# Performance work log

Measured on AMD Instinct MI355X. Metric: run time of the kernel, lower is better.

## Reference

```python
"""Hybrid bidirectional encoder trunk: 4 layers of parallel head groups (Hymba-style).

Each layer is one gated mixer sub-layer over the residual stream:
  h = RMSNorm(x)
  [f_in | q | k | v | gate] = h @ W_in        (one combined input projection)
  Fourier group : Re(DFT2 over (positions, group channels)) per channel group -> per-group linear map
  Diff-attn group: two softmax maps per head, (A1 - lambda*A2) @ V, QK-norm + partial rotary, sub-RMSNorm
  y = concat([fourier_out, attn_out]) * silu(gate)
  x = x + y @ W_out
16 learned meta tokens are prepended before layer 0 and dropped at the end.

Inputs:
  x            (BATCH, SEQ, D_MODEL)
  meta_tokens  (N_META, D_MODEL)
  norm_gain    (DEPTH, D_MODEL)
  w_in         (DEPTH, D_MODEL, IN_WIDTH)
  w_fourier    (DEPTH, N_FOURIER_GROUPS, FOURIER_GROUP_DIM, FOURIER_GROUP_DIM)
  q_norm_gain, k_norm_gain, lambda_q1, lambda_k1, lambda_q2, lambda_k2  (DEPTH, HEAD_DIM)
  subln_gain   (DEPTH, V_HEAD_DIM)
  w_out        (DEPTH, MIX_WIDTH, D_MODEL)
Output: (BATCH, SEQ, D_MODEL)
"""
import math
import jax, jax.numpy as jnp
from jax import lax

D_MODEL = 1024
BATCH = 8
SEQ = 4096
DEPTH = 4

MIX_WIDTH = D_MODEL
FOURIER_WIDTH = MIX_WIDTH // 2
ATTN_WIDTH = MIX_WIDTH - FOURIER_WIDTH
N_FOURIER_GROUPS = 4
FOURIER_GROUP_DIM = FOURIER_WIDTH // N_FOURIER_GROUPS
N_ATTN_HEADS = 4
HEAD_DIM = ATTN_WIDTH // (2 * N_ATTN_HEADS)
V_HEAD_DIM = 2 * HEAD_DIM
QK_WIDTH = N_ATTN_HEADS * 2 * HEAD_DIM
V_WIDTH = N_ATTN_HEADS * V_HEAD_DIM
IN_WIDTH = FOURIER_WIDTH + 2 * QK_WIDTH + V_WIDTH + MIX_WIDTH
ROT_DIM = HEAD_DIM // 4
ROPE_THETA = 500000.0
N_META = 16
Q_BLOCK = 128
NORM_EPS = 1e-6


def rms_norm(x, g, eps=NORM_EPS):
    xf = x.astype(jnp.float32)
    y = xf * lax.rsqrt(jnp.mean(xf * xf, axis=-1, keepdims=True) + eps)
    return y.astype(x.dtype) * g


def rope_tables(length):
    inv_freq = ROPE_THETA ** (-jnp.arange(0, ROT_DIM, 2, dtype=jnp.float32) / ROT_DIM)
    pos = jnp.arange(length, dtype=jnp.float32)
    ang = pos[:, None] * inv_freq[None, :]
    return jnp.cos(ang), jnp.sin(ang)


def apply_partial_rotary(x, cos, sin):
    xr = x[..., :ROT_DIM].astype(jnp.float32)
    half = ROT_DIM // 2
    x1, x2 = xr[..., :half], xr[..., half:]
    c = cos[None, :, None, None, :]
    s = sin[None, :, None, None, :]
    rot = jnp.concatenate([x1 * c - x2 * s, x2 * c + x1 * s], axis=-1)
    return jnp.concatenate([rot.astype(x.dtype), x[..., ROT_DIM:]], axis=-1)


def fourier_mixer(f_in, w_f):
    b, l, _ = f_in.shape
    u = f_in.reshape(b, l, N_FOURIER_GROUPS, FOURIER_GROUP_DIM).astype(jnp.float32)
    f = jnp.fft.fft2(u, axes=(1, 3), norm="ortho").real.astype(f_in.dtype)
    out = jnp.einsum('blgc,gce->blge', f, w_f)
    return out.reshape(b, l, FOURIER_WIDTH)


def diff_attention(q, k, v, lam):
    b, l = q.shape[0], q.shape[1]
    seq = l - N_META
    scale = HEAD_DIM ** -0.5
    vf = v.astype(jnp.float32)
    lam_f = lam.astype(jnp.float32)

    def attend(qb):
        s = jnp.einsum('bqhcd,bkhcd->bhcqk', qb, k).astype(jnp.float32) * scale
        p = jax.nn.softmax(s, axis=-1)
        a = p[:, :, 0] - lam_f * p[:, :, 1]
        o = jnp.einsum('bhqk,bkhd->bqhd', a, vf)
        return o.astype(v.dtype)

    o_meta = attend(q[:, :N_META])
    nb = seq // Q_BLOCK
    q_real = q[:, N_META:].reshape(b, nb, Q_BLOCK, N_ATTN_HEADS, 2, HEAD_DIM)
    o_real = lax.map(attend, jnp.moveaxis(q_real, 1, 0))
    o_real = jnp.moveaxis(o_real, 0, 1).reshape(b, seq, N_ATTN_HEADS, V_HEAD_DIM)
    return jnp.concatenate([o_meta, o_real], axis=1)


def setup_inputs(seed: int = 0) -> dict:
    key = jax.random.key(seed)
    ks = jax.random.split(key, 16)
    f32 = jnp.float32
    x = jax.random.normal(ks[0], (BATCH, SEQ, D_MODEL), f32)
    meta_tokens = jax.random.normal(ks[1], (N_META, D_MODEL), f32)
    norm_gain = 1.0 + 0.02 * jax.random.normal(ks[2], (DEPTH, D_MODEL), f32)
    w_in = jax.random.normal(ks[3], (DEPTH, D_MODEL, IN_WIDTH), f32) * D_MODEL ** -0.5
    w_fourier = jax.random.normal(ks[4], (DEPTH, N_FOURIER_GROUPS, FOURIER_GROUP_DIM, FOURIER_GROUP_DIM), f32) * FOURIER_GROUP_DIM ** -0.5
    q_norm_gain = 1.0 + 0.02 * jax.random.normal(ks[5], (DEPTH, HEAD_DIM), f32)
    k_norm_gain = 1.0 + 0.02 * jax.random.normal(ks[6], (DEPTH, HEAD_DIM), f32)
    lambda_q1 = 0.1 * jax.random.normal(ks[7], (DEPTH, HEAD_DIM), f32)
    lambda_k1 = 0.1 * jax.random.normal(ks[8], (DEPTH, HEAD_DIM), f32)
    lambda_q2 = 0.1 * jax.random.normal(ks[9], (DEPTH, HEAD_DIM), f32)
    lambda_k2 = 0.1 * jax.random.normal(ks[10], (DEPTH, HEAD_DIM), f32)
    subln_gain = 1.0 + 0.02 * jax.random.normal(ks[11], (DEPTH, V_HEAD_DIM), f32)
    w_out = jax.random.normal(ks[12], (DEPTH, MIX_WIDTH, D_MODEL), f32) * MIX_WIDTH ** -0.5
    return {"x": x, "meta_tokens": meta_tokens, "norm_gain": norm_gain, "w_in": w_in,
            "w_fourier": w_fourier, "q_norm_gain": q_norm_gain, "k_norm_gain": k_norm_gain,
            "lambda_q1": lambda_q1, "lambda_k1": lambda_k1, "lambda_q2": lambda_q2,
            "lambda_k2": lambda_k2, "subln_gain": subln_gain, "w_out": w_out}


def reference(x, meta_tokens, norm_gain, w_in, w_fourier, q_norm_gain, k_norm_gain,
              lambda_q1, lambda_k1, lambda_q2, lambda_k2, subln_gain, w_out):
    b = x.shape[0]
    meta = jnp.broadcast_to(meta_tokens[None].astype(x.dtype), (b, N_META, D_MODEL))
    h_res = jnp.concatenate([meta, x], axis=1)
    l = h_res.shape[1]
    cos, sin = rope_tables(l)
    splits = [FOURIER_WIDTH, FOURIER_WIDTH + QK_WIDTH, FOURIER_WIDTH + 2 * QK_WIDTH,
              FOURIER_WIDTH + 2 * QK_WIDTH + V_WIDTH]

    for li in range(DEPTH):
        lambda_init = 0.8 - 0.6 * math.exp(-0.3 * li)
        h = rms_norm(h_res, norm_gain[li])
        proj = h @ w_in[li]
        f_in, q, k, v, gate = jnp.split(proj, splits, axis=-1)

        f_out = fourier_mixer(f_in, w_fourier[li])

        q = q.reshape(b, l, N_ATTN_HEADS, 2, HEAD_DIM)
        k = k.reshape(b, l, N_ATTN_HEADS, 2, HEAD_DIM)
        v = v.reshape(b, l, N_ATTN_HEADS, V_HEAD_DIM)
        q = apply_partial_rotary(rms_norm(q, q_norm_gain[li]), cos, sin)
        k = apply_partial_rotary(rms_norm(k, k_norm_gain[li]), cos, sin)
        lam = (jnp.exp(jnp.sum(lambda_q1[li].astype(jnp.float32) * lambda_k1[li].astype(jnp.float32)))
               - jnp.exp(jnp.sum(lambda_q2[li].astype(jnp.float32) * lambda_k2[li].astype(jnp.float32)))
               + lambda_init)
        o = diff_attention(q, k, v, lam)
        o = rms_norm(o, subln_gain[li]) * (1.0 - lambda_init)
        a_out = o.reshape(b, l, V_WIDTH)

        y = jnp.concatenate([f_out, a_out], axis=-1) * jax.nn.silu(gate)
        h_res = h_res + y @ w_out[li]

    return h_res[:, N_META:]
```

## Files before the change

kernel.hip:

```cpp
#include <hip/hip_runtime.h>
#include <hip/hip_bf16.h>
#include <hip/hip_cooperative_groups.h>
#include <cstdio>
#include <cstdint>
namespace cg = cooperative_groups;

#ifndef MULTI_LAUNCH
#define MULTI_LAUNCH 0
#endif

typedef unsigned short u16;
using bf16x8 = __attribute__((ext_vector_type(8))) short;
using s16x4  = __attribute__((ext_vector_type(4))) short;
using f32x4  = __attribute__((ext_vector_type(4))) float;
using f32x16 = __attribute__((ext_vector_type(16))) float;
using u32x4  = __attribute__((ext_vector_type(4))) unsigned;
using u32x2  = __attribute__((ext_vector_type(2))) unsigned;

constexpr int NB = 8, SEQ = 4096, NMETA = 16, L = 4112, DM = 1024, DEPTH = 4;
constexpr int R = NB * L;
constexpr int RP = 33024;
constexpr int INW = 3072;
constexpr int NH = 4;
constexpr int LP = 4224;
// ... 302 lines not shown
    __builtin_amdgcn_global_load_lds((const unsigned*)((const char*)(gbase) + (voff)[_i]), (PG8_LAS unsigned*)(lds + (bufoff) + ldsw + _i * 8192), 16, 0, 0); } while (0)
#define PG8_LDA(dst, b, h) do { _Pragma("unroll") for (int m = 0; m < 4; ++m) _Pragma("unroll") for (int k = 0; k < 2; ++k) dst[m][k] = *(const PG8_LAS bf16x8*)(lds + PG8_SA(b, h) + aoff + m * 2048 + k * 1024); } while (0)
#define PG8_LDB(dst, b, h) do { _Pragma("unroll") for (int n = 0; n < 2; ++n) _Pragma("unroll") for (int k = 0; k < 2; ++k) dst[n][k] = *(const PG8_LAS bf16x8*)(lds + PG8_SB(b, h) + boff + n * 2048 + k * 1024); } while (0)
#define PG8_MMA(ai, bj, At, Bt) do { __builtin_amdgcn_s_setprio(1); _Pragma("unroll") for (int m = 0; m < 4; ++m) _Pragma("unroll") for (int n = 0; n < 2; ++n) _Pragma("unroll") for (int k = 0; k < 2; ++k) \
    acc[ai][bj][m][n] = __builtin_amdgcn_mfma_f32_16x16x32_bf16(Bt[n][k], At[m][k], acc[ai][bj][m][n], 0, 0, 0); __builtin_amdgcn_s_setprio(0); } while (0)
#define PG8_WAIT_V(n) asm volatile("s_waitcnt vmcnt(" #n ")" ::: "memory")
#define PG8_WAIT_L(n) asm volatile("s_waitcnt lgkmcnt(" #n ")" ::: "memory")
#define PG8_BAR __builtin_amdgcn_s_barrier()
#define PG8_SCHED __builtin_amdgcn_sched_barrier(0)
  Unit cur, nxt; int ui = 0;
  if (!S.next(0, cur)) return;
  f32x4 acc[2][2][4][2];
#pragma unroll
  for (int a = 0; a < 2; ++a)
#pragma unroll
    for (int b = 0; b < 2; ++b)
#pragma unroll
      for (int m = 0; m < 4; ++m)
#pragma unroll
        for (int n = 0; n < 2; ++n) acc[a][b][m][n] = (f32x4){0.f, 0.f, 0.f, 0.f};
  bf16x8 At[4][2], B0[2][2], B1[2][2];
  const char* cA = (const char*)g.A + (size_t)cur.pm * tstep; const char* cB = (const char*)g.Bt + (size_t)cur.pn * tstep;
  S.a_ready(cur);
  PG8_STAGE(PG8_SB(0, 0), cB, voffB); PG8_STAGE(PG8_SA(0, 0), cA, voffA); PG8_STAGE(PG8_SB(0, 1), cB + hstep, voffB); PG8_STAGE(PG8_SA(0, 1), cA + hstep, voffA);
  if (wr == 1) PG8_BAR;
  PG8_WAIT_V(4); PG8_BAR;
  PG8_STAGE(PG8_SB(1, 0), cB + kstep, voffB); PG8_STAGE(PG8_SA(1, 0), cA + kstep, voffA); PG8_STAGE(PG8_SB(1, 1), cB + hstep + kstep, voffB);
  PG8_WAIT_V(6); PG8_BAR;
  for (;;) {
    const bool has_next = S.next(ui + 1, nxt);
    const char* nA = has_next ? (const char*)g.A + (size_t)nxt.pm * tstep : cA; const char* nB = has_next ? (const char*)g.Bt + (size_t)nxt.pn * tstep : cB;
    for (int t = 0; t < nt; t += 2) {
      const bool last = (t == nt - 2);
      const char* a1 = cA + (size_t)(t + 1) * kstep;
      const char* a2 = last ? nA : cA + (size_t)(t + 2) * kstep; const char* b2 = last ? nB : cB + (size_t)(t + 2) * kstep;
      const char* a3 = a2 + kstep; const char* b3 = b2 + kstep;
      if (last && has_next) S.a_ready(nxt);
      PG8_LDB(B0, 0, 0); PG8_SCHED; PG8_LDA(At, 0, 0); PG8_STAGE(PG8_SA(1, 1), a1 + hstep, voffA);
      PG8_WAIT_L(8); PG8_BAR; PG8_WAIT_L(0); PG8_MMA(0, 0, At, B0); PG8_BAR; PG8_SCHED;
      PG8_LDB(B1, 0, 1); PG8_STAGE(PG8_SB(0, 0), b2, voffB);
      PG8_BAR; PG8_WAIT_L(0); PG8_MMA(0, 1, At, B1); PG8_BAR;
      PG8_LDA(At, 0, 1); PG8_STAGE(PG8_SA(0, 0), a2, voffA);
      PG8_BAR; PG8_WAIT_L(0); PG8_MMA(1, 0, At, B0); PG8_BAR; PG8_SCHED;
      PG8_STAGE(PG8_SB(0, 1), b2 + hstep, voffB);
      PG8_WAIT_V(6); PG8_BAR; PG8_MMA(1, 1, At, B1); PG8_BAR;
      PG8_LDB(B0, 1, 0); PG8_SCHED; PG8_LDA(At, 1, 0); PG8_STAGE(PG8_SA(0, 1), a2 + hstep, voffA);
      PG8_WAIT_L(8); PG8_BAR; PG8_WAIT_L(0); PG8_MMA(0, 0, At, B0); PG8_BAR; PG8_SCHED;
      PG8_LDB(B1, 1, 1); PG8_STAGE(PG8_SB(1, 0), b3, voffB);
      PG8_BAR; PG8_WAIT_L(0); PG8_MMA(0, 1, At, B1); PG8_BAR;
      PG8_LDA(At, 1, 1); PG8_STAGE(PG8_SA(1, 0), a3, voffA);
      PG8_BAR; PG8_WAIT_L(0); PG8_MMA(1, 0, At, B0); PG8_BAR; PG8_SCHED;
      PG8_STAGE(PG8_SB(1, 1), b3 + hstep, voffB);
      PG8_WAIT_V(6); PG8_BAR; PG8_MMA(1, 1, At, B1); PG8_BAR;
    }
    E(acc, cur, wr, wc, fr, fq);
    S.done(lane);
    if (!has_next) break;
#pragma unroll
    for (int a = 0; a < 2; ++a)
#pragma unroll
      for (int b = 0; b < 2; ++b)
#pragma unroll
        for (int m = 0; m < 4; ++m)
#pragma unroll
          for (int n = 0; n < 2; ++n) acc[a][b][m][n] = (f32x4){0.f, 0.f, 0.f, 0.f};
    cur = nxt; cA = nA; cB = nB; ++ui;
  }
  PG8_WAIT_V(0);
  if (wr == 0) PG8_BAR;
  PG8_BAR;
#undef PG8_SA
#undef PG8_SB
#undef PG8_STAGE
#undef PG8_LDA
#undef PG8_LDB
#undef PG8_MMA
#undef PG8_WAIT_V
#undef PG8_WAIT_L
#undef PG8_BAR
#undef PG8_SCHED
}
}

DI float row_scale(const float* rsp, int row) {
  const f32x4* rp = (const f32x4*)(rsp + (size_t)row * 16);
  const f32x4 a0 = rp[0], a1 = rp[1], a2 = rp[2], a3 = rp[3];
  const float s = ((a0[0] + a0[1]) + (a0[2] + a0[3])) + ((a1[0] + a1[1]) + (a1[2] + a1[3])) + ((a2[0] + a2[1]) + (a2[2] + a2[3])) + ((a3[0] + a3[1]) + (a3[2] + a3[3]));
  return rsqrtf(s * (1.0f / DM) + EPS);
}

struct EpiA {
  char* ws; int li;
  DI void operator()(const f32x4 (&acc)[2][2][4][2], const pg8::Unit& u, int wr, int wc, int fr, int fq) const {
    const int mt = u.pm, nt = u.pn;
    const float* rsp = (const float*)(ws + OFF_RSS);
    const int b0 = (mt * 256) / L;
    const int rbase = mt * 256 + wr * 64 + fr;
    float scv[2][4];
    {
      const int lane_ = fq * 16 + fr, r0_ = mt * 256 + wr * 64 + lane_;
      const float so0 = row_scale(rsp, r0_ < R ? r0_ : 0), so1 = row_scale(rsp, r0_ + 128 < R ? r0_ + 128 : 0);
#pragma unroll
      for (int m = 0; m < 4; ++m) { scv[0][m] = __shfl(so0, m * 16 + fr); scv[1][m] = __shfl(so1, m * 16 + fr); }
    }
    if (nt < 2) {
      u16* uta = (u16*)(ws + OFF_UTA); u16* utb = (u16*)(ws + OFF_UTB);
      const int chb = nt * 256 + wc * 64 + 8 * fq;
#pragma unroll
      for (int ai = 0; ai < 2; ++ai)
#pragma unroll
        for (int m = 0; m < 4; ++m) {
          const int row = rbase + ai * 128 + m * 16;
          if (row < R) {
            int b, l; row_bl(row, b0, b, l);
            const float sc = scv[ai][m];
            u16* dst = (l <= LH) ? uta + (size_t)b * 512 * KP + l : utb + (size_t)b * 512 * KP + (L - l);
#pragma unroll
            for (int bj = 0; bj < 2; ++bj)
#pragma unroll
              for (int n = 0; n < 2; ++n)
#pragma unroll
                for (int j = 0; j < 4; ++j) dst[(size_t)(chb + bj * 32 + n * 4 + j) * KP] = f2bf(acc[ai][bj][m][n][j] * sc);
          }
          CBAR();
        }
    } else if (nt < 6) {
      const bool isq = nt < 4;
      const int gi = (isq ? nt - 2 : nt - 4) * 4 + wc;
      const int h = gi >> 1, comp = gi & 1;
      const float* gain = (const float*)(ws + OFF_SMALL) + (isq ? 0 : 256) + li * 64 + 8 * fq;
      const f32x4 g00 = *(const f32x4*)(gain), g01 = *(const f32x4*)(gain + 4), g10 = *(const f32x4*)(gain + 32), g11 = *(const f32x4*)(gain + 36);
      const float qsc = isq ? 0.125f * 1.4426950408889634f : 1.0f;
      const float* rope = (const float*)(ws + OFF_ROPE);
      u16* dbase = (u16*)(ws + (isq ? OFF_QN : OFF_KN));
#pragma unroll
      for (int ai = 0; ai < 2; ++ai)
#pragma unroll
        for (int m = 0; m < 4; ++m) {
          const int row = rbase + ai * 128 + m * 16;
          const bool valid = row < R;
          const int rowc = valid ? row : 0;
          int b, l; row_bl(rowc, valid ? b0 : 0, b, l);
          const float sc = scv[ai][m];
          f32x4 v00 = acc[ai][0][m][0] * sc, v01 = acc[ai][0][m][1] * sc, v10 = acc[ai][1][m][0] * sc, v11 = acc[ai][1][m][1] * sc;
          float ss = 0.f;
#pragma unroll
          for (int j = 0; j < 4; ++j) ss += v00[j] * v00[j] + v01[j] * v01[j] + v10[j] * v10[j] + v11[j] * v11[j];
          ss += __shfl_xor(ss, 16); ss += __shfl_xor(ss, 32);
          const float rq = rsqrtf(ss * (1.0f / 64.f) + EPS) * qsc;
          v00 = v00 * g00 * rq; v01 = v01 * g01 * rq; v10 = v10 * g10 * rq; v11 = v11 * g11 * rq;
          const f32x4 c0 = *(const f32x4*)(rope + l * 16), c1 = *(const f32x4*)(rope + l * 16 + 4), s0 = *(const f32x4*)(rope + l * 16 + 8), s1 = *(const f32x4*)(rope + l * 16 + 12);
          f32x4 p0, p1;
#pragma unroll
          for (int j = 0; j < 4; ++j) { p0[j] = __shfl_xor(v00[j], 16); p1[j] = __shfl_xor(v01[j], 16); }
          if (fq == 0) { v00 = v00 * c0 - p0 * s0; v01 = v01 * c1 - p1 * s1; }
          else if (fq == 1) { v00 = v00 * c0 + p0 * s0; v01 = v01 * c1 + p1 * s1; }
          if (valid) {
            u16* dst = dbase + (((size_t)(b * NH + h)) * LP + l) * 128 + comp * 64 + 8 * fq;
            u32x4 w0 = {cvtpk(v00[0], v00[1]), cvtpk(v00[2], v00[3]), cvtpk(v01[0], v01[1]), cvtpk(v01[2], v01[3])};
            u32x4 w1 = {cvtpk(v10[0], v10[1]), cvtpk(v10[2], v10[3]), cvtpk(v11[0], v11[1]), cvtpk(v11[2], v11[3])};
            *(u32x4*)(dst) = w0; *(u32x4*)(dst + 32) = w1;
          }
          CBAR();
        }
    } else if (nt < 8) {
      const int cv = (nt - 6) * 256 + wc * 64;
      const int h = cv >> 7, dv = (cv & 127) + 8 * fq;
      u16* vt = (u16*)(ws + OFF_VN);
#pragma unroll
      for (int ai = 0; ai < 2; ++ai)
#pragma unroll
        for (int m = 0; m < 4; ++m) {
          const int row = rbase + ai * 128 + m * 16;
          if (row < R) {
            int b, l; row_bl(row, b0, b, l);
            const float sc = scv[ai][m];
            const int o = l & 15;
            const int pos = (l & ~15) + 8 * ((o >> 2) & 1) + 4 * (o >> 3) + (o & 3);
            u16* dst = vt + ((size_t)(b * NH + h) * 128 + dv) * LP + pos;
#pragma unroll
            for (int bj = 0; bj < 2; ++bj)
#pragma unroll
              for (int n = 0; n < 2; ++n)
#pragma unroll
                for (int j = 0; j < 4; ++j) dst[(size_t)(bj * 32 + n * 4 + j) * LP] = f2bf(acc[ai][bj][m][n][j] * sc);
          }
          CBAR();
        }
    } else {
      u16* gg = (u16*)(ws + OFF_GG);
      const int cgc = (nt - 8) * 256 + wc * 64 + 8 * fq;
#pragma unroll
      for (int ai = 0; ai < 2; ++ai)
#pragma unroll
        for (int m = 0; m < 4; ++m) {
          const int row = rbase + ai * 128 + m * 16;
          if (row < R) {
            const float sc = scv[ai][m];
            u16* dst = gg + (size_t)row * DM + cgc;
#pragma unroll
            for (int bj = 0; bj < 2; ++bj) {
              f32x4 a = acc[ai][bj][m][0] * sc, c = acc[ai][bj][m][1] * sc;
#pragma unroll
              for (int j = 0; j < 4; ++j) { a[j] = a[j] * __builtin_amdgcn_rcpf(1.0f + __expf(-a[j])); c[j] = c[j] * __builtin_amdgcn_rcpf(1.0f + __expf(-c[j])); }
              u32x4 w = {cvtpk(a[0], a[1]), cvtpk(a[2], a[3]), cvtpk(c[0], c[1]), cvtpk(c[2], c[3])};
              *(u32x4*)(dst + bj * 32) = w;
            }
          }
          CBAR();
        }
    }
  }
};
DI void phaseA(const P2& p, int li, char* smem, int mode, int pn, unsigned* sig) {
  pg8::Gemm g; g.A = (const u16*)(p.ws + OFF_XB); g.Bt = (const u16*)(p.ws + OFF_WIN) + (size_t)li * INW * DM; g.M = RP; g.N = INW; g.K = DM;
  pg8::Order S; S.mode = mode; S.st.init(RP - 256, INW, gridDim.x, blockIdx.x); S.pm = RP / 256 - 1; S.pn = pn; S.sig = sig; S.bready = nullptr;
  EpiA E; E.ws = p.ws; E.li = li;
  pg8::gemm_phase((PG8_LAS unsigned char*)smem, g, S, E);
}

struct EpiC {
  char* ws; float* out; const float* x; const float* meta; int li;
  DI void operator()(const f32x4 (&acc)[2][2][4][2], const pg8::Unit& u, int wr, int wc, int fr, int fq) const {
    const int mt = u.pm, nt = u.pn;
    const bool last = (li == DEPTH - 1), first = (li == 0);
    u16* xb = (u16*)(ws + OFF_XB);
    float* rsp = (float*)(ws + OFF_RSS);
    const int b0 = (mt * 256) / L;
    const int rbase = mt * 256 + wr * 64 + fr;
    const int cb = nt * 256 + wc * 32 + 8 * fq;
#pragma unroll
    for (int ai = 0; ai < 2; ++ai)
#pragma unroll
      for (int m = 0; m < 4; ++m) {
        const int row = rbase + ai * 128 + m * 16;
        const bool valid = row < R;
        float ss = 0.f;
        if (valid) {
          int b, l; row_bl(row, b0, b, l);
          u16* xr = xb + (size_t)row * DM + cb;
          const float* xin = (l < NMETA ? meta + (size_t)l * DM : x + ((size_t)b * SEQ + (l - NMETA)) * DM) + cb;
          float* orow = out + ((size_t)b * SEQ + (l - NMETA)) * DM + cb;
#pragma unroll
          for (int bj = 0; bj < 2; ++bj) {
            f32x4 a, c;
            if (first) { a = *(const f32x4*)(xin + bj * 128); c = *(const f32x4*)(xin + bj * 128 + 4); }
            else { const u32x4 w = *(const u32x4*)(xr + bj * 128);
              a = f32x4{__uint_as_float(w[0] << 16), __uint_as_float(w[0] & 0xffff0000u), __uint_as_float(w[1] << 16), __uint_as_float(w[1] & 0xffff0000u)};
              c = f32x4{__uint_as_float(w[2] << 16), __uint_as_float(w[2] & 0xffff0000u), __uint_as_float(w[3] << 16), __uint_as_float(w[3] & 0xffff0000u)}; }
            a += acc[ai][bj][m][0]; c += acc[ai][bj][m][1];
            if (last) { if (l >= NMETA) { *(f32x4*)(orow + bj * 128) = a; *(f32x4*)(orow + bj * 128 + 4) = c; } }
            else { u32x4 w = {cvtpk(a[0], a[1]), cvtpk(a[2], a[3]), cvtpk(c[0], c[1]), cvtpk(c[2], c[3])}; *(u32x4*)(xr + bj * 128) = w; }
#pragma unroll
            for (int j = 0; j < 4; ++j) ss += a[j] * a[j] + c[j] * c[j];
          }
        }
        ss += __shfl_xor(ss, 16); ss += __shfl_xor(ss, 32);
        if (valid && !last && fq == 0) rsp[(size_t)row * 16 + nt * 4 + wc] = ss;
        if (m == 1 || m == 3) CBAR();
      }
  }
};
DI void phaseC(const P2& p, int li, char* smem, int mode, int pn, unsigned* sig) {
  pg8::Gemm g; g.A = (const u16*)(p.ws + OFF_GY); g.Bt = (const u16*)(p.ws + OFF_WOUT) + (size_t)li * DM * DM; g.M = RP; g.N = DM; g.K = DM;
  pg8::Order S; S.mode = mode; S.st.init(li == DEPTH - 1 ? RP : RP - 256, DM, gridDim.x, blockIdx.x); S.pm = RP / 256 - 1; S.pn = pn; S.sig = sig;
  S.bready = nullptr;
  EpiC E; E.ws = p.ws; E.out = p.out; E.x = p.x; E.meta = p.meta; E.li = li;
  pg8::gemm_phase((PG8_LAS unsigned char*)smem, g, S, E);
}

#define KSWZ(row, colB) ((row) * 256 + ((colB) ^ (((row) & 15) << 4)))
DI int v_st(int k, int c) { const int kk = (k & ~0xC) | ((k & 4) << 1) | ((k & 8) >> 1); return ((kk >> 3) * 4 + (c >> 5)) * 512 + ((kk & 7) * 32 + (c & 31)) * 2; }
DI int v_rd_base(int lane) { return ((lane & 3) << 3) | (((lane >> 2) & 3) << 6) | (((lane >> 4) & 1) << 5) | (((lane >> 5) & 1) << 8); }
constexpr int v_rd_off(int d0, int ks, int half) { return d0 * 512 + ks * 4096 + half * 2048; }
template <int OFF> DI s16x4 tr_read(int vb) {
  s16x4 r; asm volatile("ds_read_b64_tr_b16 %0, %1 offset:%2" : "=&v"(r) : "v"(vb), "i"(OFF) : "memory"); return r;
}
template <int D0> DI void pv_one(f32x16& od, int vb, bf16x8 pa0, bf16x8 pa1, bf16x8 pa2, bf16x8 pa3) {
  const s16x4 l0 = tr_read<v_rd_off(D0, 0, 0)>(vb), h0 = tr_read<v_rd_off(D0, 0, 1)>(vb), l1 = tr_read<v_rd_off(D0, 1, 0)>(vb), h1 = tr_read<v_rd_off(D0, 1, 1)>(vb);
  const s16x4 l2 = tr_read<v_rd_off(D0, 2, 0)>(vb), h2 = tr_read<v_rd_off(D0, 2, 1)>(vb), l3 = tr_read<v_rd_off(D0, 3, 0)>(vb), h3 = tr_read<v_rd_off(D0, 3, 1)>(vb);
  asm volatile("s_waitcnt lgkmcnt(0)" ::: "memory"); __builtin_amdgcn_sched_barrier(0);
#define PKV(Lo, Hi) (bf16x8){Lo[0], Lo[1], Lo[2], Lo[3], Hi[0], Hi[1], Hi[2], Hi[3]}
  od = MFMA32(pa0, PKV(l0, h0), od);
  od = MFMA32(pa1, PKV(l1, h1), od);
  od = MFMA32(pa2, PKV(l2, h2), od);
  od = MFMA32(pa3, PKV(l3, h3), od);
#undef PKV
}

DI void attn_tile(const P2& p, int li, int item, char* smem) {
  const int tid = opaque_tid(), wid = tid >> 6, lane = tid & 63, r32 = lane & 31, hi = lane >> 5;
  const int cm = wid >> 2, rg = wid & 3;
  const int bh = item / 33, qb = item - bh * 33;
  const int b = bh >> 2, h = bh & 3;
  const u16* Qh = (const u16*)(p.ws + OFF_QN) + (size_t)bh * LP * 128;
  const u16* Kh = (const u16*)(p.ws + OFF_KN) + (size_t)bh * LP * 128;
  const u16* Vh = (const u16*)(p.ws + OFF_VN) + (size_t)bh * 128 * LP;
  const float* cst = (const float*)(p.ws + OFF_CST) + li * 8;
  const float lam = cst[0], oml = cst[1];
  const int lq = qb * 128 + rg * 32 + r32;
  bf16x8 qr[4];
#pragma unroll
  for (int d0 = 0; d0 < 4; ++d0) qr[d0] = *(const bf16x8*)(Qh + (size_t)lq * 128 + cm * 64 + d0 * 16 + hi * 8);
  const int sr = tid >> 4, sc = (tid & 15) * 8;
  const int kst0 = KSWZ(sr, sc * 2), kst1 = KSWZ(32 + sr, sc * 2);
  const int vrow = tid >> 3, vch = tid & 7;
  const int vst0 = 16384 + vrow * 128 + ((vch ^ ((vrow >> 1) & 7)) << 4), vst1 = vst0 + 64 * 128;
  int voff[4];
#pragma unroll
  for (int ks = 0; ks < 4; ++ks) voff[ks] = 16384 + r32 * 128 + (((2 * ks + hi) ^ ((r32 >> 1) & 7)) << 4);
  int koff[4];
#pragma unroll
  for (int d0 = 0; d0 < 4; ++d0) koff[d0] = r32 * 256 + ((cm * 128 + d0 * 32 + hi * 16) ^ ((r32 & 15) << 4));
  f32x16 o[4];
#pragma unroll
  for (int d = 0; d < 4; ++d)
#pragma unroll
    for (int r = 0; r < 16; ++r) o[d][r] = 0.f;
  float lsum = 0.f;
  u32x4 gk0, gk1, gv0, gv1;
  f32x16 pA0, pA1, pB0, pB1;
  bf16x8 pa0, pa1, pa2, pa3;
#define SBAR() __builtin_amdgcn_sched_barrier(0)
  const u16* kp_ = Kh + (size_t)sr * 128 + sc; const u16* vp_ = Vh + (size_t)vrow * LP + vch * 8;
#define LOADT(jt) do { gk0 = *(const u32x4*)(kp_); gk1 = *(const u32x4*)(kp_ + 32 * 128); \
    gv0 = *(const u32x4*)(vp_); gv1 = *(const u32x4*)(vp_ + (size_t)64 * LP); kp_ += 64 * 128; vp_ += 64; } while (0)
#define WRITET(ro) do { *(u32x4*)(smem + (ro) + kst0) = gk0; *(u32x4*)(smem + (ro) + kst1) = gk1; \
    *(u32x4*)(smem + (ro) + vst0) = gv0; *(u32x4*)(smem + (ro) + vst1) = gv1; } while (0)
#define QKMM(P0, P1, kb_) do { _Pragma("unroll") for (int d0 = 0; d0 < 4; ++d0) { \
      const bf16x8 b0_ = *(const bf16x8*)((kb_) + koff[d0]); const bf16x8 b1_ = *(const bf16x8*)((kb_) + koff[d0] + 8192); \
      P0 = MFMA32(b0_, qr[d0], P0); P1 = MFMA32(b1_, qr[d0], P1); } } while (0)
  \
  \
#define QKT(P0, P1, ro, MASKED) do { const char* kb_ = smem + (ro); \
    _Pragma("unroll") for (int r = 0; r < 16; ++r) { P0[r] = 0.f; P1[r] = 0.f; } \
    QKMM(P0, P1, kb_); \
    if (MASKED) { _Pragma("unroll") for (int r = 8; r < 16; ++r) P0[r] = -1e30f; _Pragma("unroll") for (int r = 0; r < 16; ++r) P1[r] = -1e30f; } } while (0)
#define EXPS(P0, P1) do { _Pragma("unroll") for (int r = 0; r < 16; ++r) { P0[r] = __builtin_amdgcn_exp2f(P0[r]); P1[r] = __builtin_amdgcn_exp2f(P1[r]); } } while (0)
#define EXPH(P, B0_) do { _Pragma("unroll") for (int r = 0; r < 8; ++r) P[(B0_) + r] = __builtin_amdgcn_exp2f(P[(B0_) + r]); } while (0)
#define PK4(P, BASE, OUT) do { u32x4 w = {cvtpk(P[BASE + 0], P[BASE + 1]), cvtpk(P[BASE + 2], P[BASE + 3]), cvtpk(P[BASE + 4], P[BASE + 5]), cvtpk(P[BASE + 6], P[BASE + 7])}; \
    OUT = *reinterpret_cast<bf16x8*>(&w); } while (0)
#define PACK(P0, P1) do { float s0_ = P0[0], s1_ = P0[1], s2_ = P0[2], s3_ = P0[3]; \
    _Pragma("unroll") for (int r = 4; r < 16; r += 4) { s0_ = addf(s0_, P0[r]); s1_ = addf(s1_, P0[r + 1]); s2_ = addf(s2_, P0[r + 2]); s3_ = addf(s3_, P0[r + 3]); } \
    _Pragma("unroll") for (int r = 0; r < 16; r += 4) { s0_ = addf(s0_, P1[r]); s1_ = addf(s1_, P1[r + 1]); s2_ = addf(s2_, P1[r + 2]); s3_ = addf(s3_, P1[r + 3]); } \
    lsum += (s0_ + s1_) + (s2_ + s3_); \
    PK4(P0, 0, pa0); PK4(P0, 8, pa1); PK4(P1, 0, pa2); PK4(P1, 8, pa3); } while (0)
#define PVD(D0, vb) do { const bf16x8 v0_ = *(const bf16x8*)((vb) + voff[0] + (D0) * 4096), v1_ = *(const bf16x8*)((vb) + voff[1] + (D0) * 4096); \
    const bf16x8 v2_ = *(const bf16x8*)((vb) + voff[2] + (D0) * 4096), v3_ = *(const bf16x8*)((vb) + voff[3] + (D0) * 4096); \
    o[D0] = MFMA32(pa0, v0_, o[D0]); o[D0] = MFMA32(pa1, v1_, o[D0]); o[D0] = MFMA32(pa2, v2_, o[D0]); o[D0] = MFMA32(pa3, v3_, o[D0]); } while (0)
#define STEP(C0, C1, N0, N1, jj, NX, MASKED) do { const int j_ = (jj); \
    if (j_ + 2 < NKT) WRITET(r2); \
    if (j_ + 3 < NKT) LOADT(j_ + 3); \
    SBAR(); \
    if (act) { if (NX) QKT(N0, N1, r1, MASKED); \
    PACK(C0, C1); } \
    SBAR(); \
    if (act) { const char* vb_ = smem + r0; \
      PVD(0, vb_); if (NX) EXPH(N0, 0); \
      PVD(1, vb_); if (NX) EXPH(N0, 8); \
      PVD(2, vb_); if (NX) EXPH(N1, 0); \
      PVD(3, vb_); if (NX) EXPH(N1, 8); } \
    SBAR(); \
    __syncthreads(); \
    { const int t_ = r0; r0 = r1; r1 = r2; r2 = t_; } } while (0)
  int r0 = 0, r1 = 32768, r2 = 65536;
  LOADT(0); WRITET(0); LOADT(1); WRITET(32768); LOADT(2);
  __syncthreads();
  const bool act = (qb < 32) || (rg == 0);
  QKT(pA0, pA1, 0, 0); EXPS(pA0, pA1);
  for (int j = 0; j < NKT - 3; j += 2) {
    STEP(pA0, pA1, pB0, pB1, j, 1, 0);
    STEP(pB0, pB1, pA0, pA1, j + 1, 1, 0);
  }
  STEP(pA0, pA1, pB0, pB1, NKT - 3, 1, 0);
  STEP(pB0, pB1, pA0, pA1, NKT - 2, 1, 1);
  STEP(pA0, pA1, pB0, pB1, NKT - 1, 0, 0);
#undef STEP
#undef PVD
#undef PACK
#undef PK4
#undef EXPS
#undef EXPH
#undef QKT
#undef QKMM
#undef LOADT
#undef WRITET
  lsum += __shfl_xor(lsum, 32);
  float inv = 1.0f / lsum; if (cm == 1) inv *= lam;
  float* li_l = (float*)(smem + 98304) + wid * 32;
  if (hi == 0) li_l[r32] = inv;
  __syncthreads();
  float rl[16];
#pragma unroll
  for (int r = 0; r < 16; ++r) rl[r] = li_l[crow(r, hi)];
#pragma unroll
  for (int d = 0; d < 4; ++d)
#pragma unroll
    for (int r = 0; r < 16; ++r) o[d][r] *= rl[r];
  float* xbuf = (float*)smem + rg * 4096;
  if (cm == 1) {
#pragma unroll
    for (int d = 0; d < 4; ++d)
#pragma unroll
      for (int r = 0; r < 16; ++r) xbuf[crow(r, hi) * 128 + d * 32 + r32] = o[d][r];
  }
  __syncthreads();
  if (cm == 0) {
    u16* gy = (u16*)(p.ws + OFF_GY); const u16* gg = (const u16*)(p.ws + OFF_GG);
    const float* sg = (const float*)(p.ws + OFF_SMALL) + 512 + li * 128;
    const float s0 = sg[r32], s1 = sg[32 + r32], s2 = sg[64 + r32], s3 = sg[96 + r32];
#pragma unroll
    for (int r = 0; r < 16; ++r) {
      const int rr = crow(r, hi);
      const float v0 = o[0][r] - xbuf[rr * 128 + r32], v1 = o[1][r] - xbuf[rr * 128 + 32 + r32];
      const float v2 = o[2][r] - xbuf[rr * 128 + 64 + r32], v3 = o[3][r] - xbuf[rr * 128 + 96 + r32];
      float ss = v0 * v0 + v1 * v1 + v2 * v2 + v3 * v3;
      ss += __shfl_xor(ss, 1); ss += __shfl_xor(ss, 2); ss += __shfl_xor(ss, 4); ss += __shfl_xor(ss, 8); ss += __shfl_xor(ss, 16);
      const float rinv = rsqrtf(ss * (1.0f / 128.f) + EPS) * oml;
      xbuf[rr * 128 + r32] = v0 * rinv * s0; xbuf[rr * 128 + 32 + r32] = v1 * rinv * s1;
      xbuf[rr * 128 + 64 + r32] = v2 * rinv * s2; xbuf[rr * 128 + 96 + r32] = v3 * rinv * s3;
    }
    asm volatile("s_waitcnt lgkmcnt(0)" ::: "memory");
#pragma unroll
    for (int it = 0; it < 8; ++it) {
      const int rw = it * 4 + (lane >> 4), c8 = (lane & 15) * 8;
      const int l = qb * 128 + rg * 32 + rw;
      const f32x4 a = *(const f32x4*)(xbuf + rw * 128 + c8), c = *(const f32x4*)(xbuf + rw * 128 + c8 + 4);
      if (l < L) {
        const size_t go = ((size_t)(b * L + l)) * DM + 512 + h * 128 + c8;
        const u32x4 gt = *(const u32x4*)(gg + go);
        u32x4 w;
        w[0] = cvtpk(a[0] * __uint_as_float(gt[0] << 16), a[1] * __uint_as_float(gt[0] & 0xffff0000u));
        w[1] = cvtpk(a[2] * __uint_as_float(gt[1] << 16), a[3] * __uint_as_float(gt[1] & 0xffff0000u));
        w[2] = cvtpk(c[0] * __uint_as_float(gt[2] << 16), c[1] * __uint_as_float(gt[2] & 0xffff0000u));
        w[3] = cvtpk(c[2] * __uint_as_float(gt[3] << 16), c[3] * __uint_as_float(gt[3] & 0xffff0000u));
        *(u32x4*)(gy + go) = w;
      }
    }
  }
  __syncthreads();
}

DI void fourier_tile(const P2& p, int li, int item, char* smem) {
  const int tid = opaque_tid(), wid = tid >> 6, lane = tid & 63, fr = lane & 15, fq = lane >> 4;
  const int qd = wid >> 2, wq = wid & 3;
  const int b = item / 36, rem = item - b * 36, g = rem / 9, kt = rem - g * 9;
  const u16* Cm = (const u16*)(p.ws + OFF_CM); const u16* Sm = (const u16*)(p.ws + OFF_SM);
  const u16* uta = (const u16*)(p.ws + OFF_UTA); const u16* utb = (const u16*)(p.ws + OFF_UTB);
  char* As = smem; char* Bs = smem + 65536;
  const int srow = tid >> 3, scc = tid & 7;
  const int soff = srow * 128 + ((scc ^ ((srow >> 1) & 7)) << 4);
  const u16* cgp = Cm + (size_t)(kt * 128 + srow) * KP + scc * 8;
  const u16* sgp = Sm + (size_t)(kt * 128 + srow) * KP + scc * 8;
  const u16* uap = uta + ((size_t)(b * 512 + g * 128 + srow)) * KP + scc * 8;
  const u16* ubp = utb + ((size_t)(b * 512 + g * 128 + srow)) * KP + scc * 8;
  u32x4 raA[4], ruaA[2], rubA[2];
#define FLOAD(ra, rua, rub, k2) do { ra[0] = *(const u32x4*)(cgp + (k2) * 64); ra[1] = *(const u32x4*)(cgp + (size_t)64 * KP + (k2) * 64); \
    ra[2] = *(const u32x4*)(sgp + (k2) * 64); ra[3] = *(const u32x4*)(sgp + (size_t)64 * KP + (k2) * 64); \
    rua[0] = *(const u32x4*)(uap + (k2) * 64); rua[1] = *(const u32x4*)(uap + (size_t)64 * KP + (k2) * 64); \
    rub[0] = *(const u32x4*)(ubp + (k2) * 64); rub[1] = *(const u32x4*)(ubp + (size_t)64 * KP + (k2) * 64); } while (0)
#define FWRITE(ra, rua, rub, bf) do { _Pragma("unroll") for (int i = 0; i < 4; ++i) *(u32x4*)(As + (bf) * 32768 + soff + i * 8192) = ra[i]; \
    _Pragma("unroll") for (int i = 0; i < 2; ++i) { u32x4 ev, ov; \
      _Pragma("unroll") for (int d = 0; d < 4; ++d) { const unsigned ua_ = rua[i][d], ub_ = rub[i][d]; \
        const float al = __uint_as_float(ua_ << 16), ah = __uint_as_float(ua_ & 0xffff0000u); \
        const float bl = __uint_as_float(ub_ << 16), bh_ = __uint_as_float(ub_ & 0xffff0000u); \
        ev[d] = cvtpk(al + bl, ah + bh_); ov[d] = cvtpk(al - bl, ah - bh_); } \
      *(u32x4*)(Bs + (bf) * 32768 + soff + i * 8192) = ev; *(u32x4*)(Bs + (bf) * 32768 + 16384 + soff + i * 8192) = ov; } } while (0)
  f32x4 acc[8][2], acc2[8][2];
#pragma unroll
  for (int m = 0; m < 8; ++m) { acc[m][0] = f32x4{0.f, 0.f, 0.f, 0.f}; acc[m][1] = f32x4{0.f, 0.f, 0.f, 0.f}; acc2[m][0] = f32x4{0.f, 0.f, 0.f, 0.f}; acc2[m][1] = f32x4{0.f, 0.f, 0.f, 0.f}; }
  const bf16x8 sgn = {0, (short)0x8000, 0, (short)0x8000, 0, (short)0x8000, 0, (short)0x8000};
  const int aoff0 = (qd * 128 + fr) * 128, boff0 = (qd * 128 + wq * 32 + fr) * 128, swz = fr >> 1;
  constexpr int NK2 = KP / 64;
#define FCOMP(buf) do { const char* Ab = As + (buf) * 32768; const char* Bb = Bs + (buf) * 32768; \
    _Pragma("unroll") for (int ks = 0; ks < 2; ++ks) { const int co = ((ks * 4 + fq) ^ swz) << 4; \
      const bf16x8 bf0 = *(const bf16x8*)(Bb + boff0 + co), bf1 = *(const bf16x8*)(Bb + boff0 + 2048 + co); \
      const bf16x8 bal0 = bf0 ^ sgn, bal1 = bf1 ^ sgn; \
      _Pragma("unroll") for (int mh = 0; mh < 2; ++mh) { bf16x8 af[4]; \
        _Pragma("unroll") for (int m = 0; m < 4; ++m) af[m] = *(const bf16x8*)(Ab + aoff0 + (mh * 4 + m) * 2048 + co); \
        _Pragma("unroll") for (int m = 0; m < 4; ++m) { acc[mh * 4 + m][0] = MFMA16(af[m], bf0, acc[mh * 4 + m][0]); acc[mh * 4 + m][1] = MFMA16(af[m], bf1, acc[mh * 4 + m][1]); \
          acc2[mh * 4 + m][0] = MFMA16(af[m], bal0, acc2[mh * 4 + m][0]); acc2[mh * 4 + m][1] = MFMA16(af[m], bal1, acc2[mh * 4 + m][1]); } } } } while (0)
  FLOAD(raA, ruaA, rubA, 0); FWRITE(raA, ruaA, rubA, 0);
  __syncthreads();
  for (int k2 = 0; k2 < NK2; ++k2) {
    const int buf = k2 & 1;
    if (k2 + 1 < NK2) FLOAD(raA, ruaA, rubA, k2 + 1);
    FCOMP(buf);
    if (k2 + 1 < NK2) FWRITE(raA, ruaA, rubA, buf ^ 1);
    __syncthreads();
  }
#undef FLOAD
#undef FWRITE
#undef FCOMP
  u16* gy = (u16*)(p.ws + OFF_GY); const u16* gg = (const u16*)(p.ws + OFF_GG);
  const u16* Mb = (const u16*)(p.ws + OFF_MCS) + ((size_t)(li * 4 + g) * 128) * 256;
  const int arow = wid * 16 + fr;
#pragma clang loop unroll(disable)
  for (int pass = 0; pass < 2; ++pass) {
#pragma unroll
    for (int m = 0; m < 8; ++m)
#pragma unroll
      for (int n = 0; n < 2; ++n)
#pragma unroll
        for (int j = 0; j < 4; ++j) {
          const int row = m * 16 + fq * 4 + j, col = qd * 128 + wq * 32 + n * 16 + fr;
          *(u16*)(smem + row * 512 + ((((col >> 3) ^ (row & 15))) << 4) + (col & 7) * 2) = f2bf(acc[m][n][j]);
        }
    __syncthreads();
    f32x4 accP[8], accQ[8];
#pragma unroll
    for (int n = 0; n < 8; ++n) { accP[n] = f32x4{0.f, 0.f, 0.f, 0.f}; accQ[n] = f32x4{0.f, 0.f, 0.f, 0.f}; }
#pragma clang loop unroll(disable)
    for (int ks = 0; ks < 4; ++ks) {
      const bf16x8 a = *(const bf16x8*)(smem + arow * 512 + (((ks * 4 + fq) ^ fr) << 4));
#pragma unroll
      for (int n = 0; n < 8; ++n) {
        const bf16x8 bb = *(const bf16x8*)(Mb + (size_t)(n * 16 + fr) * 256 + ks * 32 + fq * 8);
        accP[n] = MFMA16(a, bb, accP[n]);
      }
    }
#pragma clang loop unroll(disable)
    for (int ks = 4; ks < 8; ++ks) {
      const bf16x8 a = *(const bf16x8*)(smem + arow * 512 + (((ks * 4 + fq) ^ fr) << 4));
#pragma unroll
      for (int n = 0; n < 8; ++n) {
        const bf16x8 bb = *(const bf16x8*)(Mb + (size_t)(n * 16 + fr) * 256 + ks * 32 + fq * 8);
        accQ[n] = MFMA16(a, bb, accQ[n]);
      }
    }
    const float sq = pass ? -1.f : 1.f;
    float* stg = (float*)(smem + 65536 + wid * 8192);
#pragma unroll
    for (int half = 0; half < 2; ++half) {
      const float sh = half ? -sq : sq;
#pragma unroll
      for (int n = 0; n < 8; ++n)
#pragma unroll
        for (int j = 0; j < 4; ++j) stg[(fq * 4 + j) * 128 + n * 16 + fr] = accP[n][j] + sh * accQ[n][j];
      asm volatile("s_waitcnt lgkmcnt(0)" ::: "memory");
#pragma unroll
      for (int it = 0; it < 4; ++it) {
        const int rw = it * 4 + (lane >> 4), c8 = (lane & 15) * 8;
        const int k0 = kt * 128 + wid * 16 + rw;
        const int kk = pass ? LH - k0 : k0;
        bool ok = (k0 <= LH / 2) && !(pass && k0 == LH / 2);
        if (half) ok = ok && (kk >= 1) && (kk < LH);
        const int orow = half ? L - kk : kk;
        const f32x4 a = *(const f32x4*)(stg + rw * 128 + c8), c = *(const f32x4*)(stg + rw * 128 + c8 + 4);
        if (ok) {
          const size_t o1 = ((size_t)(b * L + orow)) * DM + g * 128 + c8;
          const u32x4 gt = *(const u32x4*)(gg + o1);
          u32x4 w;
          w[0] = cvtpk(a[0] * __uint_as_float(gt[0] << 16), a[1] * __uint_as_float(gt[0] & 0xffff0000u));
          w[1] = cvtpk(a[2] * __uint_as_float(gt[1] << 16), a[3] * __uint_as_float(gt[1] & 0xffff0000u));
          w[2] = cvtpk(c[0] * __uint_as_float(gt[2] << 16), c[1] * __uint_as_float(gt[2] & 0xffff0000u));
          w[3] = cvtpk(c[2] * __uint_as_float(gt[3] << 16), c[3] * __uint_as_float(gt[3] & 0xffff0000u));
          *(u32x4*)(gy + o1) = w;
        }
      }
      asm volatile("s_waitcnt lgkmcnt(0)" ::: "memory");
    }
    __syncthreads();
#pragma unroll
    for (int m = 0; m < 8; ++m) { acc[m][0] = acc2[m][0]; acc[m][1] = acc2[m][1]; }
  }
}

constexpr int N_ATT = NB * NH * 33;
constexpr int N_FOU = NB * 4 * 9;
#ifndef REPA
#define REPA 1
#endif
#ifndef REPB
#define REPB 1
#endif
#ifndef REPB_MODE
#define REPB_MODE 0
#endif
DI void phaseB(const P2& p, int li, char* smem, int rep) {
  int* qb_ = (int*)(p.ws + OFF_Q) + (li * 2 + rep) * 256;
  unsigned* bdone = (unsigned*)(p.ws + OFF_Q) + (li * 2) * 256 + 128;
  int* s_item = (int*)(smem + 131072);
  unsigned* sig1 = (unsigned*)(p.ws + OFF_CNT) + 40 + 2 * li + 1;
  const int myx = (int)(__builtin_amdgcn_s_getreg((3 << 11) | 20) & 7u);
  int d = 0;
  for (;;) {
    if (threadIdx.x == 0) {
      int dd = d, idx = -1, xq = 0;
      while (dd < 8) {
        xq = (myx + dd) & 7;
        idx = atomicAdd(qb_ + xq * 16, 1);
        if (idx < 168) break;
        idx = -1; ++dd;
      }
      s_item[0] = idx; s_item[1] = xq; s_item[3] = dd;
    }
    __syncthreads();
    const int idx = __builtin_amdgcn_readfirstlane(s_item[0]), xq = __builtin_amdgcn_readfirstlane(s_item[1]);
    d = __builtin_amdgcn_readfirstlane(s_item[3]);
    __syncthreads();
    if (idx < 0) break;
    const int grp = idx / 42, r = idx - grp * 42;
    int isf, sub;
    if (grp < 3) { const int f0 = (r * 9) / 42, f1 = ((r + 1) * 9) / 42; isf = f1 > f0; sub = isf ? f0 : r - f0; }
    else { isf = r >= 33; sub = isf ? r - 33 : r; }
    const int pair = xq + 8 * grp, bat = pair >> 2;
    if (bat == NB - 1) wait_sig(sig1, 96u);
    if (!isf) attn_tile(p, li, pair * 33 + sub, smem);
    else fourier_tile(p, li, bat * 36 + (pair & 3) * 9 + sub, smem);
  }
}

__global__ void __launch_bounds__(512) mega(Params p, int ph_begin, int ph_end) {
  __shared__ __attribute__((aligned(16))) char smem[131072 + 64 + 1024];
  if (ph_begin == 0) {
    phase0(p, smem);
    if (ph_end > 1) cg::this_grid().sync();
  }
  P2 q; q.out = p.out; q.ws = p.ws; q.x = p.x; q.meta = p.meta;
  unsigned nbar = 0;
#pragma clang loop unroll(disable)
  for (int ph = (ph_begin < 1 ? 1 : ph_begin); ph < ph_end; ++ph) {
    const int li = (ph - 1) / 3, s = (ph - 1) % 3;
    unsigned* sig0 = (unsigned*)(q.ws + OFF_CNT) + 40 + 2 * li;
    unsigned* sig1 = sig0 + 1;
    const int bx = blockIdx.x;
    { int mode = -1, lc = li;
      if (s == 2) mode = 0; else if (s == 1 && li > 0 && bx < 4) { mode = 1; lc = li - 1; }
      if (mode >= 0) phaseC(q, lc, smem, mode, bx, sig0); }
    { int mode = -1;
      if (s == 0) mode = 0; else if (s == 1 && bx >= 4 && bx < 16) { mode = 1; wait_sig(sig0, li > 0 ? 32u : 0u); }
      if (mode >= 0) phaseA(q, li, smem, mode, bx - 4, sig1); }
    if (s == 1) { for (int rep = 0; rep < REPB; ++rep) phaseB(q, li, smem, rep); }
    if (ph + 1 < ph_end) { ++nbar; grid_barrier((unsigned*)(q.ws + OFF_CNT) + 32, nbar * gridDim.x); }
  }
}

extern "C" void kernel_launch(void* const* d_in, const int* in_sizes, int n_in, void* d_out, int out_size, void* d_ws, size_t ws_size, hipStream_t stream) {
  if (ws_size < WS_END) { fprintf(stderr, "workspace too small: %zu < %zu\n", ws_size, (size_t)WS_END); return; }
  Params p{};
  p.x = (const float*)d_in[0]; p.meta = (const float*)d_in[1]; p.norm_gain = (const float*)d_in[2]; p.w_in = (const float*)d_in[3];
  p.w_f = (const float*)d_in[4]; p.qg = (const float*)d_in[5]; p.kg = (const float*)d_in[6]; p.lq1 = (const float*)d_in[7];
  p.lk1 = (const float*)d_in[8]; p.lq2 = (const float*)d_in[9]; p.lk2 = (const float*)d_in[10]; p.subln = (const float*)d_in[11];
  p.w_out = (const float*)d_in[12]; p.out = (float*)d_out; p.ws = (char*)d_ws;
  constexpr int NPH = 1 + 3 * DEPTH;
#if MULTI_LAUNCH
  for (int ph = 0; ph < NPH; ++ph) hipLaunchKernelGGL(mega, dim3(256), dim3(512), 0, stream, p, ph, ph + 1);
#else
  static int grid_blocks = 0;
  if (!grid_blocks) {
    int dev = 0, cus = 0, per_cu = 0;
    hipGetDevice(&dev);
    hipDeviceGetAttribute(&cus, hipDeviceAttributeMultiprocessorCount, dev);
    hipOccupancyMaxActiveBlocksPerMultiprocessor(&per_cu, mega, 512, 0);
    if (per_cu < 1) per_cu = 1;
    grid_blocks = cus * 1;
  }
  int b0 = 0, b1 = NPH;
  void* args[] = {&p, &b0, &b1};
  hipError_t e = hipLaunchCooperativeKernel((void*)mega, dim3(grid_blocks), dim3(512), args, 0, stream);
  if (e != hipSuccess) fprintf(stderr, "cooperative launch failed: %s (grid %d)\n", hipGetErrorString(e), grid_blocks);
#endif
}
```

Baseline: 4.492 ms.

## Stream attention K/V tiles directly into LDS with async global_load_lds ring

Replaces the register-staged K/V tile loads (global to registers, then registers to LDS) in the differential-attention tile loop with direct global-to-LDS loads. It uses a four-slot ring indexed by tile number and precomputes swizzled global offsets so the LDS layout stays as before. Synchronisation moves from __syncthreads plus a register write phase to explicit vmcnt/lgkmcnt waits and s_barrier. This is meant to save VGPRs and the extra LDS write instructions. In exchange the kernel needs a fourth 32 KB LDS slot that overlaps the post-loop scratch area, and it depends on hand-placed waitcnt counts being correct.

```diff
diff --git a/kernel.hip b/kernel.hip
--- a/kernel.hip
+++ b/kernel.hip
@@ -628,10 +628,15 @@
   bf16x8 qr[4];
 #pragma unroll
   for (int d0 = 0; d0 < 4; ++d0) qr[d0] = *(const bf16x8*)(Qh + (size_t)lq * 128 + cm * 64 + d0 * 16 + hi * 8);
-  const int sr = tid >> 4, sc = (tid & 15) * 8;
-  const int kst0 = KSWZ(sr, sc * 2), kst1 = KSWZ(32 + sr, sc * 2);
-  const int vrow = tid >> 3, vch = tid & 7;
-  const int vst0 = 16384 + vrow * 128 + ((vch ^ ((vrow >> 1) & 7)) << 4), vst1 = vst0 + 64 * 128;
+  PG8_LAS unsigned char* ldsp = (PG8_LAS unsigned char*)smem;
+  const int widu = __builtin_amdgcn_readfirstlane(wid);
+  int kgo[2], vgo[2];
+#pragma unroll
+  for (int q = 0; q < 2; ++q) {
+    const int rowk = 8 * wid + 4 * q + (lane >> 4), rowv = 16 * wid + 8 * q + (lane >> 3);
+    kgo[q] = rowk * 128 + (((lane & 15) ^ (rowk & 15)) << 3);
+    vgo[q] = rowv * LP + (((lane & 7) ^ ((rowv >> 1) & 7)) << 3);
+  }
   int voff[4];
 #pragma unroll
   for (int ks = 0; ks < 4; ++ks) voff[ks] = 16384 + r32 * 128 + (((2 * ks + hi) ^ ((r32 >> 1) & 7)) << 4);
@@ -644,15 +649,12 @@
 #pragma unroll
     for (int r = 0; r < 16; ++r) o[d][r] = 0.f;
   float lsum = 0.f;
-  u32x4 gk0, gk1, gv0, gv1;
   f32x16 pA0, pA1, pB0, pB1;
   bf16x8 pa0, pa1, pa2, pa3;
 #define SBAR() __builtin_amdgcn_sched_barrier(0)
-  const u16* kp_ = Kh + (size_t)sr * 128 + sc; const u16* vp_ = Vh + (size_t)vrow * LP + vch * 8;
-#define LOADT(jt) do { gk0 = *(const u32x4*)(kp_); gk1 = *(const u32x4*)(kp_ + 32 * 128); \
-    gv0 = *(const u32x4*)(vp_); gv1 = *(const u32x4*)(vp_ + (size_t)64 * LP); kp_ += 64 * 128; vp_ += 64; } while (0)
-#define WRITET(ro) do { *(u32x4*)(smem + (ro) + kst0) = gk0; *(u32x4*)(smem + (ro) + kst1) = gk1; \
-    *(u32x4*)(smem + (ro) + vst0) = gv0; *(u32x4*)(smem + (ro) + vst1) = gv1; } while (0)
+#define GLDS(t, slot) do { const u16* kt_ = Kh + (size_t)(t) * 64 * 128; const u16* vt_ = Vh + (size_t)(t) * 64; \
+    _Pragma("unroll") for (int q = 0; q < 2; ++q) __builtin_amdgcn_global_load_lds((const unsigned*)(kt_ + kgo[q]), (PG8_LAS unsigned*)(ldsp + (slot) + (2 * widu + q) * 1024), 16, 0, 0); \
+    _Pragma("unroll") for (int q = 0; q < 2; ++q) __builtin_amdgcn_global_load_lds((const unsigned*)(vt_ + vgo[q]), (PG8_LAS unsigned*)(ldsp + (slot) + 16384 + (2 * widu + q) * 1024), 16, 0, 0); } while (0)
 #define QKMM(P0, P1, kb_) do { _Pragma("unroll") for (int d0 = 0; d0 < 4; ++d0) { \
       const bf16x8 b0_ = *(const bf16x8*)((kb_) + koff[d0]); const bf16x8 b1_ = *(const bf16x8*)((kb_) + koff[d0] + 8192); \
       P0 = MFMA32(b0_, qr[d0], P0); P1 = MFMA32(b1_, qr[d0], P1); } } while (0)
@@ -675,23 +677,25 @@
     const bf16x8 v2_ = *(const bf16x8*)((vb) + voff[2] + (D0) * 4096), v3_ = *(const bf16x8*)((vb) + voff[3] + (D0) * 4096); \
     o[D0] = MFMA32(pa0, v0_, o[D0]); o[D0] = MFMA32(pa1, v1_, o[D0]); o[D0] = MFMA32(pa2, v2_, o[D0]); o[D0] = MFMA32(pa3, v3_, o[D0]); } while (0)
 #define STEP(C0, C1, N0, N1, jj, NX, MASKED) do { const int j_ = (jj); \
-    if (j_ + 2 < NKT) WRITET(r2); \
-    if (j_ + 3 < NKT) LOADT(j_ + 3); \
+    if (j_ + 3 < NKT) GLDS(j_ + 3, ((j_ + 3) & 3) * 32768);          \
     SBAR(); \
-    if (act) { if (NX) QKT(N0, N1, r1, MASKED); \
+    if (act) { if (NX) QKT(N0, N1, ((j_ + 1) & 3) * 32768, MASKED); \
     PACK(C0, C1); } \
     SBAR(); \
-    if (act) { const char* vb_ = smem + r0; \
+    if (act) { const char* vb_ = smem + (j_ & 3) * 32768; \
       PVD(0, vb_); if (NX) EXPH(N0, 0); \
       PVD(1, vb_); if (NX) EXPH(N0, 8); \
       PVD(2, vb_); if (NX) EXPH(N1, 0); \
       PVD(3, vb_); if (NX) EXPH(N1, 8); } \
     SBAR(); \
-    __syncthreads(); \
-    { const int t_ = r0; r0 = r1; r1 = r2; r2 = t_; } } while (0)
-  int r0 = 0, r1 = 32768, r2 = 65536;
-  LOADT(0); WRITET(0); LOADT(1); WRITET(32768); LOADT(2);
-  __syncthreads();
+    if (j_ + 3 < NKT) asm volatile("s_waitcnt vmcnt(4)" ::: "memory"); else asm volatile("s_waitcnt vmcnt(0)" ::: "memory");     \
+    asm volatile("s_waitcnt lgkmcnt(0)" ::: "memory"); \
+    __builtin_amdgcn_s_barrier(); \
+    asm volatile("" ::: "memory"); SBAR(); } while (0)
+  GLDS(0, 0); GLDS(1, 32768); GLDS(2, 65536);
+  asm volatile("s_waitcnt vmcnt(4)" ::: "memory");
+  __builtin_amdgcn_s_barrier();
+  asm volatile("" ::: "memory"); SBAR();
   const bool act = (qb < 32) || (rg == 0);
   QKT(pA0, pA1, 0, 0); EXPS(pA0, pA1);
   for (int j = 0; j < NKT - 3; j += 2) {
@@ -701,6 +705,7 @@
   STEP(pA0, pA1, pB0, pB1, NKT - 3, 1, 0);
   STEP(pB0, pB1, pA0, pA1, NKT - 2, 1, 1);
   STEP(pA0, pA1, pB0, pB1, NKT - 1, 0, 0);
+  __syncthreads();
 #undef STEP
 #undef PVD
 #undef PACK
@@ -709,8 +714,7 @@
 #undef EXPH
 #undef QKT
 #undef QKMM
-#undef LOADT
-#undef WRITET
+#undef GLDS
   lsum += __shfl_xor(lsum, 32);
   float inv = 1.0f / lsum; if (cm == 1) inv *= lam;
   float* li_l = (float*)(smem + 98304) + wid * 32;
```

Result: no change. 4.456 ms (-0.8%).
